# Optimization experiments

Measured on AMD Instinct MI355X. Metric: run time of the kernel, lower is better.

Reference implementation:

```python
import jax, jax.numpy as jnp
from jax import lax
import numpy as np

D_MODEL = 1024
BATCH = 16
SEQ = 2048
DEPTH = 4

GRID_W = 64
CTX_LEN = 256

MLA_HEADS = 8
MLA_Q_LORA = 384
MLA_KV_LORA = 256
MLA_NOPE = 64
MLA_ROPE = 32
MLA_V = 64
MLA_WIDTH = MLA_HEADS * MLA_V
ROPE_BASE = 10000.0
Q_BLOCK = 128

CONV_WIDTH = 512
CONV_K = 3

RW_HEADS = 8
RW_HEAD = 64
RW_WIDTH = RW_HEADS * RW_HEAD
RW_DECAY_LORA = 64
RW_ICLR_LORA = 64
RW_GATE_LORA = 128
RW_GN_EPS = 64e-5
RW_IN = 3 * RW_WIDTH + 2 * RW_DECAY_LORA + 2 * RW_ICLR_LORA + RW_GATE_LORA

N_BRANCH = 3
IN_SPLITS = (MLA_Q_LORA, MLA_KV_LORA, MLA_ROPE, CONV_WIDTH, CONV_WIDTH, CONV_WIDTH, RW_IN, N_BRANCH * D_MODEL)
D_IN = MLA_Q_LORA + MLA_KV_LORA + MLA_ROPE + 3 * CONV_WIDTH + RW_IN + N_BRANCH * D_MODEL

D_FF = -(-(8 * D_MODEL) // (3 * 256)) * 256

LN_EPS = 1e-5
RMS_EPS = 1e-6


F32 = jnp.float32


def _split(x, sizes):
    offs = np.cumsum(sizes)[:-1].tolist()
    return jnp.split(x, offs, axis=-1)


def layer_norm(x, g, b):
    xf = x.astype(F32)
    mu = jnp.mean(xf, -1, keepdims=True)
    var = jnp.mean(jnp.square(xf - mu), -1, keepdims=True)
    return ((xf - mu) * lax.rsqrt(var + LN_EPS) * g + b).astype(x.dtype)


def rms_norm(x, g):
    xf = x.astype(F32)
    return (xf * lax.rsqrt(jnp.mean(jnp.square(xf), -1, keepdims=True) + RMS_EPS) * g).astype(x.dtype)


def modulate(x, shift, scale):
    return x * (1.0 + scale) + shift


def axial_rope_angles(seq_len):
    rows = seq_len // GRID_W
    row = jnp.repeat(jnp.arange(rows), GRID_W).astype(F32)
    col = jnp.tile(jnp.arange(GRID_W), rows).astype(F32)
    axis_dim = MLA_ROPE // 2
    inv = ROPE_BASE ** (-jnp.arange(0, axis_dim, 2, dtype=F32) / axis_dim)
    return row[:, None] * inv, col[:, None] * inv


def _rot(x, ang):
    x1, x2 = jnp.split(x, 2, axis=-1)
    cos, sin = jnp.cos(ang).astype(x.dtype), jnp.sin(ang).astype(x.dtype)
    return jnp.concatenate([x1 * cos - x2 * sin, x1 * sin + x2 * cos], axis=-1)


def axial_rope(x, ang_row, ang_col):
    extra = (1,) * (x.ndim - 3)
    ar = ang_row.reshape(ang_row.shape[0], *extra, ang_row.shape[-1])
    ac = ang_col.reshape(ang_col.shape[0], *extra, ang_col.shape[-1])
    xr, xc = jnp.split(x, 2, axis=-1)
    return jnp.concatenate([_rot(xr, ar), _rot(xc, ac)], axis=-1)


def mla_project(cq, ckv, krope, q_norm, w_uq, kv_norm, w_ukv, angles):
    B, T, _ = cq.shape
    q = (rms_norm(cq, q_norm) @ w_uq).reshape(B, T, MLA_HEADS, MLA_NOPE + MLA_ROPE)
    kv = (rms_norm(ckv, kv_norm) @ w_ukv).reshape(B, T, MLA_HEADS, MLA_NOPE + MLA_V)
    q_nope, q_rope = q[..., :MLA_NOPE], q[..., MLA_NOPE:]
    k_nope, v = kv[..., :MLA_NOPE], kv[..., MLA_NOPE:]
    if angles is not None:
        q_rope = axial_rope(q_rope, *angles)
        krope = axial_rope(krope, *angles)
    k_rope = jnp.broadcast_to(krope[:, :, None, :], (B, T, MLA_HEADS, MLA_ROPE))
    return (jnp.concatenate([q_nope, q_rope], -1), jnp.concatenate([k_nope, k_rope], -1), v)


def attention(q, k, v):
    s = jnp.einsum('bqhd,bkhd->bhqk', q, k, preferred_element_type=F32) * (MLA_NOPE + MLA_ROPE) ** -0.5
    p = jax.nn.softmax(s, axis=-1).astype(v.dtype)
    return jnp.einsum('bhqk,bkhd->bqhd', p, v)


def blocked_attention(q, k, v):
    B, T, H, D = q.shape
    nb = T // Q_BLOCK
    qb = q.reshape(B, nb, Q_BLOCK, H, D).swapaxes(0, 1)
    ob = lax.map(lambda qi: attention(qi, k, v), qb)
    return ob.swapaxes(0, 1).reshape(B, T, H * v.shape[-1])


def _pad_seq(u):
    return jnp.pad(u, ((0, 0), (1, 1), (0, 0)))


def short_conv(h, gate_b, gate_c, w):
    up = _pad_seq(gate_c * h)
    return gate_b * (up[:, :-2] * w[0] + up[:, 1:-1] * w[1] + up[:, 2:] * w[2])


def _heads(t):
    return t.reshape(*t.shape[:-1], RW_HEADS, RW_HEAD)


def rwkv_features(part, mu, w0, w_up, a0, a_up, g_up, k_k, k_a):
    B, T, _ = part.shape
    up = _pad_seq(part)
    part = part + (0.5 * (up[:, :-2] + up[:, 2:]) - part) * mu
    r, k, v, wd, ad, gd = _split(part, (RW_WIDTH, RW_WIDTH, RW_WIDTH, 2 * RW_DECAY_LORA, 2 * RW_ICLR_LORA, RW_GATE_LORA))
    wd = wd.reshape(B, T, 2, RW_DECAY_LORA)
    ad = ad.reshape(B, T, 2, RW_ICLR_LORA)
    w_log = -jax.nn.softplus(-(w0 + jnp.einsum('btzl,zlc->btzc', jnp.tanh(wd), w_up))) - 0.5
    decay = jnp.exp(-jnp.exp(w_log.astype(F32)))
    a = jax.nn.sigmoid(a0 + jnp.einsum('btzl,zlc->btzc', ad, a_up))
    g = jax.nn.sigmoid(gd) @ g_up
    kkf = _heads(k * k_k).astype(F32)
    kk = kkf * lax.rsqrt(jnp.maximum(jnp.sum(jnp.square(kkf), -1, keepdims=True), 1e-24))
    k_dir = k[:, :, None, :] * (1.0 + (a - 1.0) * k_a)
    return (r, k, v, g, kk, decay, a, k_dir)


def wkv_scan(state, r, w, k, v, kk, a, reverse):
    xs = tuple(jnp.moveaxis(t.astype(F32), 1, 0) for t in (r, w, k, v, kk, a))

    def step(S, inp):
        r_t, w_t, k_t, v_t, kk_t, a_t = inp
        s_kk = jnp.einsum('bhvk,bhk->bhv', S, kk_t)
        S = S * w_t[:, :, None, :] - s_kk[..., None] * (kk_t * a_t)[:, :, None, :] + v_t[..., None] * k_t[:, :, None, :]
        return S, jnp.einsum('bhvk,bhk->bhv', S, r_t)

    S, ys = lax.scan(step, state, xs, reverse=reverse)
    return S, jnp.moveaxis(ys, 0, 1)


def wkv_direction(state, feats, z, reverse):
    r, k, v, g, kk, decay, a, k_dir = feats
    return wkv_scan(state, _heads(r), _heads(decay[:, :, z]), _heads(k_dir[:, :, z]), _heads(v), kk,
                    _heads(a[:, :, z]), reverse)


def rwkv_readout(y, feats, r_k, gn_g, gn_b):
    r, k, v, g = feats[:4]
    B, T = r.shape[:2]
    mu = jnp.mean(y, -1, keepdims=True)
    var = jnp.mean(jnp.square(y - mu), -1, keepdims=True)
    yn = ((y - mu) * lax.rsqrt(var + RW_GN_EPS)).reshape(B, T, RW_WIDTH) * gn_g + gn_b
    bonus = jnp.sum(_heads(r * k * r_k).astype(F32), -1, keepdims=True) * _heads(v).astype(F32)
    return ((yn + bonus.reshape(B, T, RW_WIDTH)) * g).astype(r.dtype)


def gated_merge(gate_logits, br_a, br_b, br_c):
    gates = jax.nn.sigmoid(gate_logits).reshape(*gate_logits.shape[:-1], N_BRANCH, D_MODEL)
    return gates[..., 0, :] * br_a + gates[..., 1, :] * br_b + gates[..., 2, :] * br_c


def swiglu(h, w13, w2):
    u, gt = jnp.split(h @ w13, 2, axis=-1)
    return (jax.nn.silu(u) * gt) @ w2


def setup_inputs(seed: int = 0) -> dict:
    key = jax.random.key(seed)
    ks = iter(jax.random.split(key, 40))
    L, D = DEPTH, D_MODEL
    beta = (8.0 * DEPTH) ** -0.25

    def nrm(shape, scale):
        return jax.random.normal(next(ks), shape, F32) * scale

    return {
        "x": nrm((BATCH, SEQ, D), 1.0),
        "c": nrm((BATCH, D), 1.0),
        "ctx": nrm((BATCH, CTX_LEN, D), 1.0),
        "c_ctx": nrm((D,), 1.0),
        "mod_w": nrm((L, D, 6 * D), 0.5 * D ** -0.5),
        "mod_b": nrm((L, 6 * D), 0.02),
        "w_in": nrm((L, D, D_IN), D ** -0.5),
        "q_norm": 1.0 + nrm((L, MLA_Q_LORA), 0.02),
        "w_uq": nrm((L, MLA_Q_LORA, MLA_HEADS * (MLA_NOPE + MLA_ROPE)), MLA_Q_LORA ** -0.5),
        "kv_norm": 1.0 + nrm((L, MLA_KV_LORA), 0.02),
        "w_ukv": nrm((L, MLA_KV_LORA, MLA_HEADS * (MLA_NOPE + MLA_V)), MLA_KV_LORA ** -0.5),
        "w_o_attn": nrm((L, MLA_WIDTH, D), MLA_WIDTH ** -0.5),
        "conv_w": nrm((L, CONV_K, CONV_WIDTH), CONV_K ** -0.5),
        "w_o_conv": nrm((L, CONV_WIDTH, D), CONV_WIDTH ** -0.5),
        "rw_mu": jax.random.uniform(next(ks), (L, RW_IN), F32),
        "rw_w0": jax.random.uniform(next(ks), (L, 2, RW_WIDTH), F32, -6.0, 1.0),
        "rw_w_up": nrm((L, 2, RW_DECAY_LORA, RW_WIDTH), 0.1),
        "rw_a0": nrm((L, 2, RW_WIDTH), 0.5),
        "rw_a_up": nrm((L, 2, RW_ICLR_LORA, RW_WIDTH), RW_ICLR_LORA ** -0.5),
        "rw_g_up": nrm((L, RW_GATE_LORA, RW_WIDTH), RW_GATE_LORA ** -0.5),
        "rw_k_k": 0.85 + nrm((L, RW_WIDTH), 0.02),
        "rw_k_a": 1.0 + nrm((L, RW_WIDTH), 0.02),
        "rw_r_k": nrm((L, RW_WIDTH), 0.1),
        "rw_gn_g": 1.0 + nrm((L, RW_WIDTH), 0.02),
        "rw_gn_b": nrm((L, RW_WIDTH), 0.02),
        "w_o_rwkv": nrm((L, RW_WIDTH, D), RW_WIDTH ** -0.5),
        "w_out": nrm((L, D, D), beta * D ** -0.5),
        "ln1_g": 1.0 + nrm((L, D), 0.02),
        "ln1_b": nrm((L, D), 0.02),
        "ffn_w13": nrm((L, D, 2 * D_FF), D ** -0.5),
        "ffn_w2": nrm((L, D_FF, D), beta * D_FF ** -0.5),
        "ln2_g": 1.0 + nrm((L, D), 0.02),
        "ln2_b": nrm((L, D), 0.02),
    }


def reference(x, c, ctx, c_ctx, mod_w, mod_b, w_in, q_norm, w_uq, kv_norm, w_ukv, w_o_attn,
              conv_w, w_o_conv, rw_mu, rw_w0, rw_w_up, rw_a0, rw_a_up, rw_g_up, rw_k_k, rw_k_a,
              rw_r_k, rw_gn_g, rw_gn_b, w_o_rwkv, w_out, ln1_g, ln1_b, ffn_w13, ffn_w2, ln2_g, ln2_b):
    B, T, _ = x.shape
    angles = axial_rope_angles(T)
    alpha = (2.0 * DEPTH) ** 0.25
    s_lat = jax.nn.silu(c)
    s_ctx = jax.nn.silu(c_ctx)
    xc = ctx
    for l in range(DEPTH):
        last = l == DEPTH - 1
        sh1, sc1, g1, sh2, sc2, g2 = jnp.split((s_lat @ mod_w[l] + mod_b[l])[:, None, :], 6, axis=-1)
        csh1, csc1, cg1, csh2, csc2, cg2 = jnp.split(s_ctx @ mod_w[l] + mod_b[l], 6, axis=-1)

        cq_l, ckv_l, kr_l, ch_l, cb_l, cc_l, rw_l, gt_l = _split(modulate(x, sh1, sc1) @ w_in[l], IN_SPLITS)
        cq_c, ckv_c, kr_c, ch_c, cb_c, cc_c, rw_c, gt_c = _split(modulate(xc, csh1, csc1) @ w_in[l], IN_SPLITS)

        q_l, k_l, v_l = mla_project(cq_l, ckv_l, kr_l, q_norm[l], w_uq[l], kv_norm[l], w_ukv[l], angles)
        q_c, k_c, v_c = mla_project(cq_c, ckv_c, kr_c, q_norm[l], w_uq[l], kv_norm[l], w_ukv[l], None)
        att_l = blocked_attention(q_l, jnp.concatenate([k_c, k_l], 1), jnp.concatenate([v_c, v_l], 1))

        rw_par = (rw_mu[l], rw_w0[l], rw_w_up[l], rw_a0[l], rw_a_up[l], rw_g_up[l], rw_k_k[l], rw_k_a[l])
        feats_c = rwkv_features(rw_c, *rw_par)
        feats_l = rwkv_features(rw_l, *rw_par)
        zero_state = jnp.zeros((B, RW_HEADS, RW_HEAD, RW_HEAD), F32)
        sf_c, yf_c = wkv_direction(zero_state, feats_c, 0, False)
        sb_c, yb_c = wkv_direction(zero_state, feats_c, 1, True)
        _, yf_l = wkv_direction(sf_c, feats_l, 0, False)
        _, yb_l = wkv_direction(sb_c, feats_l, 1, True)
# ... rest of the reference not shown
```

## Files before the change

kernel.hip:

```cpp
#include <hip/hip_runtime.h>
#include <hip/hip_cooperative_groups.h>
#include <cstdio>
#include <cstdint>
namespace cg = cooperative_groups;

typedef unsigned short bf16_t;
typedef short bf16x8 __attribute__((ext_vector_type(8)));
typedef float f32x4 __attribute__((ext_vector_type(4)));

#ifndef PROBE_MASK
#define PROBE_MASK 0
#endif
constexpr int BATCH = 16, SEQ = 2048, CTXL = 256, DM = 1024, DEPTH = 4, DFF = 2816, DIN = 7200;
constexpr int TPB = SEQ + CTXL;
constexpr int MROWS = BATCH * TPB;
constexpr int NTHREADS = 512;
constexpr int LDS_BYTES = 152 * 1024;
constexpr float ALPHA = 1.681792830507429f;
constexpr float QSCALE = 0.10206207261596575f * 1.4426950408889634f;

constexpr size_t WO_IN = 0;
constexpr size_t WO_UQ = WO_IN + (size_t)7296 * 1024;
constexpr size_t WO_UKV = WO_UQ + (size_t)768 * 384;
constexpr size_t WO_OA = WO_UKV + (size_t)1024 * 256;
// ... 196 lines not shown
    issue(0, 0);
    asm volatile("s_waitcnt vmcnt(0)" ::: "memory");
    __builtin_amdgcn_s_barrier();
    asm volatile("" ::: "memory");
    for (int kt = 0; kt < nk; ++kt) {
        if (!late && kt + 1 < nk) issue(kt + 1, (kt + 1) & 1);
        const unsigned char* As = lds + (kt & 1) * STAGE;
        const unsigned char* Bs = As + 256 * 128;
#pragma unroll
        for (int ks = 0; ks < 2; ++ks) {
            if (ks == 1 && late && kt + 1 < nk) issue(kt + 1, (kt + 1) & 1);
            bf16x8 af[8], bfr[4];
            const int co = ((ks * 4 + fq) ^ sz) * 16;
#pragma unroll
            for (int m = 0; m < 8; ++m) af[m] = *(const bf16x8*)(As + (wr * 128 + m * 16 + fr) * 128 + co);
#pragma unroll
            for (int n = 0; n < 4; ++n) bfr[n] = *(const bf16x8*)(Bs + (wc * 64 + n * 16 + fr) * 128 + co);
#pragma unroll
            for (int m = 0; m < 8; ++m)
#pragma unroll
                for (int n = 0; n < 4; ++n) acc[m][n] = __builtin_amdgcn_mfma_f32_16x16x32_bf16(bfr[n], af[m], acc[m][n], 0, 0, 0);
        }
        asm volatile("s_waitcnt vmcnt(0) lgkmcnt(0)" ::: "memory");
        __builtin_amdgcn_s_barrier();
        asm volatile("" ::: "memory");
    }
}
struct Seg { const bf16_t* A; const bf16_t* Bt; int lda, a_kstep, ldb, nk; };
template <int MT, int SWAPMODE>
__device__ __forceinline__ void gemm_stream(f32x4 (&acc)[MT][4], const Seg& cur, const Seg& nxt, bool has_next, bool first, int& st,
                                            unsigned char* lds, int tid) {
    constexpr int BMr = 64 * MT;
    constexpr int STAGE = (BMr + 128) * 128;
    constexpr int NL = MT + 2;
    const int wid = __builtin_amdgcn_readfirstlane(tid >> 6), lane = tid & 63, wr = wid >> 1, wc = wid & 1, fr = lane & 15, fq = lane >> 4;
    const int lrow = 8 * wid + (lane >> 3);
    const int lch = (lane & 7) ^ ((4 * wid + (lane >> 4)) & 7);
    const bf16_t* apc = cur.A + (size_t)lrow * cur.lda + lch * 8;
    const bf16_t* bpc = cur.Bt + (size_t)lrow * cur.ldb + lch * 8;
    const bf16_t* apn = nxt.A + (size_t)lrow * nxt.lda + lch * 8;
    const bf16_t* bpn = nxt.Bt + (size_t)lrow * nxt.ldb + lch * 8;
    auto issue = [&](const bf16_t* ap, const bf16_t* bp, int lda, int ldb, int koffa, int koffb, int slot) {
        unsigned char* base = lds + slot * STAGE + wid * 1024;
#pragma unroll
        for (int i = 0; i < MT; ++i)
            __builtin_amdgcn_global_load_lds((const GLB_AS unsigned*)(ap + (size_t)i * 64 * lda + koffa), (LDS_AS unsigned*)(base + i * 8192), 16, 0, 0);
#pragma unroll
        for (int i = 0; i < 2; ++i)
            __builtin_amdgcn_global_load_lds((const GLB_AS unsigned*)(bp + (size_t)i * 64 * ldb + koffb), (LDS_AS unsigned*)(base + (BMr + i * 64) * 128), 16, 0, 0);
    };
    const bool sw = (SWAPMODE == 1) || (SWAPMODE == 2 && wc == 0);
    const int sz = fr >> 1;
    const bool late = wid >= 4;
    const int nk = cur.nk;
    int s0 = st;
    if (first) {
        const int s1 = s0 == 2 ? 0 : s0 + 1;
        issue(apc, bpc, cur.lda, cur.ldb, 0, 0, s0);
        issue(apc, bpc, cur.lda, cur.ldb, cur.a_kstep, 64, s1);
        asm volatile("s_waitcnt vmcnt(%0)" ::"n"(NL) : "memory");
        __builtin_amdgcn_s_barrier();
        asm volatile("" ::: "memory");
    }
    for (int kt = 0; kt < nk; ++kt) {
        const int s2 = s0 >= 1 ? s0 - 1 : 2;
        const int idx = kt + 2;
        const bool incur = idx < nk, doi = incur || has_next;
        if (!late && doi) { if (incur) issue(apc, bpc, cur.lda, cur.ldb, idx * cur.a_kstep, idx * 64, s2); else issue(apn, bpn, nxt.lda, nxt.ldb, (idx - nk) * nxt.a_kstep, (idx - nk) * 64, s2); }
        const unsigned char* As = lds + s0 * STAGE;
        const unsigned char* Bs = As + BMr * 128;
#pragma unroll
        for (int ks = 0; ks < 2; ++ks) {
            bf16x8 af[MT], bfr[4];
            const int co = ((ks * 4 + fq) ^ sz) * 16;
#pragma unroll
            for (int m = 0; m < MT; ++m) af[m] = *(const bf16x8*)(As + (wr * 16 * MT + m * 16 + fr) * 128 + co);
#pragma unroll
            for (int n = 0; n < 4; ++n) bfr[n] = *(const bf16x8*)(Bs + (wc * 64 + n * 16 + fr) * 128 + co);
            if (sw) {
#pragma unroll
                for (int m = 0; m < MT; ++m)
#pragma unroll
                    for (int n = 0; n < 4; ++n) acc[m][n] = __builtin_amdgcn_mfma_f32_16x16x32_bf16(bfr[n], af[m], acc[m][n], 0, 0, 0);
            } else {
#pragma unroll
                for (int m = 0; m < MT; ++m)
#pragma unroll
                    for (int n = 0; n < 4; ++n) acc[m][n] = __builtin_amdgcn_mfma_f32_16x16x32_bf16(af[m], bfr[n], acc[m][n], 0, 0, 0);
            }
        }
        if (late && doi) { if (incur) issue(apc, bpc, cur.lda, cur.ldb, idx * cur.a_kstep, idx * 64, s2); else issue(apn, bpn, nxt.lda, nxt.ldb, (idx - nk) * nxt.a_kstep, (idx - nk) * 64, s2); }
        if (doi) asm volatile("s_waitcnt vmcnt(%0) lgkmcnt(0)" ::"n"(NL) : "memory");
        else asm volatile("s_waitcnt vmcnt(0) lgkmcnt(0)" ::: "memory");
        __builtin_amdgcn_s_barrier();
        asm volatile("" ::: "memory");
        s0 = s0 == 2 ? 0 : s0 + 1;
    }
    st = s0;
}
__device__ __forceinline__ void gemm_stream256(f32x4 (&acc)[8][4], const Seg& cur, const Seg& nxt, bool has_next, bool first, int& st, unsigned char* lds, int tid) {
    constexpr int STAGE = 512 * 128;
    const int wid = __builtin_amdgcn_readfirstlane(tid >> 6), lane = tid & 63, wr = wid >> 2, wc = wid & 3, fr = lane & 15, fq = lane >> 4;
    const int lrow = 8 * wid + (lane >> 3);
    const int lch = (lane & 7) ^ ((4 * wid + (lane >> 4)) & 7);
    const bf16_t* apc = cur.A + (size_t)lrow * cur.lda + lch * 8;
    const bf16_t* bpc = cur.Bt + (size_t)lrow * cur.ldb + lch * 8;
    const bf16_t* apn = nxt.A + (size_t)lrow * nxt.lda + lch * 8;
    const bf16_t* bpn = nxt.Bt + (size_t)lrow * nxt.ldb + lch * 8;
    auto issue = [&](const bf16_t* ap, const bf16_t* bp, int lda, int ldb, int koff, int slot) {
        unsigned char* base = lds + slot * STAGE + wid * 1024;
#pragma unroll
        for (int i = 0; i < 4; ++i)
            __builtin_amdgcn_global_load_lds((const GLB_AS unsigned*)(ap + (size_t)i * 64 * lda + koff), (LDS_AS unsigned*)(base + i * 8192), 16, 0, 0);
#pragma unroll
        for (int i = 0; i < 4; ++i)
            __builtin_amdgcn_global_load_lds((const GLB_AS unsigned*)(bp + (size_t)i * 64 * ldb + koff), (LDS_AS unsigned*)(base + (256 + i * 64) * 128), 16, 0, 0);
    };
    const int sz = fr >> 1;
    const bool late = wid >= 4;
    const int nk = cur.nk;
    int s0 = st;
    if (first) {
        issue(apc, bpc, cur.lda, cur.ldb, 0, s0);
        asm volatile("s_waitcnt vmcnt(0)" ::: "memory");
        __builtin_amdgcn_s_barrier();
        asm volatile("" ::: "memory");
    }
    for (int kt = 0; kt < nk; ++kt) {
        const int idx = kt + 1;
        const bool incur = idx < nk, doi = incur || has_next;
        if (!late && doi) { if (incur) issue(apc, bpc, cur.lda, cur.ldb, idx * 64, s0 ^ 1); else issue(apn, bpn, nxt.lda, nxt.ldb, 0, s0 ^ 1); }
        const unsigned char* As = lds + s0 * STAGE;
        const unsigned char* Bs = As + 256 * 128;
#pragma unroll
        for (int ks = 0; ks < 2; ++ks) {
            if (ks == 1 && late && doi) { if (incur) issue(apc, bpc, cur.lda, cur.ldb, idx * 64, s0 ^ 1); else issue(apn, bpn, nxt.lda, nxt.ldb, 0, s0 ^ 1); }
            bf16x8 af[8], bfr[4];
            const int co = ((ks * 4 + fq) ^ sz) * 16;
#pragma unroll
            for (int m = 0; m < 8; ++m) af[m] = *(const bf16x8*)(As + (wr * 128 + m * 16 + fr) * 128 + co);
#pragma unroll
            for (int n = 0; n < 4; ++n) bfr[n] = *(const bf16x8*)(Bs + (wc * 64 + n * 16 + fr) * 128 + co);
#pragma unroll
            for (int m = 0; m < 8; ++m)
#pragma unroll
                for (int n = 0; n < 4; ++n) acc[m][n] = __builtin_amdgcn_mfma_f32_16x16x32_bf16(bfr[n], af[m], acc[m][n], 0, 0, 0);
        }
        asm volatile("s_waitcnt vmcnt(0) lgkmcnt(0)" ::: "memory");
        __builtin_amdgcn_s_barrier();
        asm volatile("" ::: "memory");
        s0 ^= 1;
    }
    st = s0;
}
template <int MT> __device__ __forceinline__ void zero_acc(f32x4 (&acc)[MT][4]) {
#pragma unroll
    for (int m = 0; m < MT; ++m)
#pragma unroll
        for (int n = 0; n < 4; ++n) acc[m][n] = (f32x4){0.f, 0.f, 0.f, 0.f};
}
__device__ __forceinline__ void tile_mn(int t, int nN, int& mt, int& nt) { const int per = 16 * nN, g = t / per, w = t % per; mt = g * 16 + (w & 15); nt = w >> 4; }

__device__ __forceinline__ int rowmap(int mode, int n) {
    if (mode == 1) return n < 672 ? n : n + 96;
    if (mode == 2) return n < DFF ? ((n >> 5) * 64 + (n & 31)) : (((n - DFF) >> 5) * 64 + 32 + ((n - DFF) & 31));
    return n;
}
__device__ __forceinline__ void convert_T(const float* __restrict__ src, int K, int N, bf16_t* __restrict__ dst, int mode, const float* __restrict__ ks, unsigned char* lds, int rot) {
    float* tile = (float*)lds;
    const int ntk = K / 64, ntn = (N + 63) / 64, tid = ltid();
    const int start = (blockIdx.x + gridDim.x - (rot % gridDim.x)) % gridDim.x;
    for (int t = start; t < ntk * ntn; t += gridDim.x) {
        const int tk = t % ntk, tn = t / ntk, k0 = tk * 64, n0 = tn * 64;
#pragma unroll
        for (int i = 0; i < 8; ++i) {
            const int kl = (tid >> 6) + 8 * i, nl = tid & 63, n = n0 + nl;
            tile[kl * 65 + nl] = n < N ? src[(size_t)(k0 + kl) * N + n] : 0.f;
        }
        __syncthreads();
        const int kp = (tid & 31) * 2;
        float s0 = 1.f, s1 = 1.f;
        if (ks) { s0 = ks[k0 + kp]; s1 = ks[k0 + kp + 1]; }
#pragma unroll
        for (int i = 0; i < 4; ++i) {
            const int nl = (tid >> 5) + 16 * i, n = n0 + nl;
            if (n < N) *(unsigned*)(dst + (size_t)rowmap(mode, n) * K + k0 + kp) = pk_bf16(tile[kp * 65 + nl] * s0, tile[(kp + 1) * 65 + nl] * s1);
        }
        __syncthreads();
    }
}
__device__ __forceinline__ void convert_layer(const Params& pin, int l, unsigned char* lds) {
    const Params p = launder(pin); l = launder_i(l);
    bf16_t* W = (bf16_t*)(p.ws + OFF_W);
    convert_T(p.w_in + (size_t)l * DM * DIN, DM, DIN, W + WO_IN, 1, nullptr, lds, 0);
    convert_T(p.ffn_w13 + (size_t)l * DM * 2 * DFF, DM, 2 * DFF, W + WO_13, 2, nullptr, lds, 40);
    convert_T(p.ffn_w2 + (size_t)l * DFF * DM, DFF, DM, W + WO_2, 0, nullptr, lds, 80);
    convert_T(p.w_out + (size_t)l * DM * DM, DM, DM, W + WO_OUT, 0, nullptr, lds, 120);
    convert_T(p.w_o_attn + (size_t)l * 512 * DM, 512, DM, W + WO_OA, 0, nullptr, lds, 136);
    convert_T(p.w_o_conv + (size_t)l * 512 * DM, 512, DM, W + WO_OC, 0, nullptr, lds, 8);
    convert_T(p.w_o_rwkv + (size_t)l * 512 * DM, 512, DM, W + WO_OR, 0, nullptr, lds, 136 + 8);
    convert_T(p.w_uq + (size_t)l * 384 * 768, 384, 768, W + WO_UQ, 0, p.q_norm + l * 384, lds, 16);
    convert_T(p.w_ukv + (size_t)l * 256 * 1024, 256, 1024, W + WO_UKV, 0, p.kv_norm + l * 256, lds, 88);
    for (int z = 0; z < 2; ++z) {
        convert_T(p.rw_w_up + ((size_t)l * 2 + z) * 64 * 512, 64, 512, W + WO_UP + (size_t)z * 512 * 64, 0, nullptr, lds, 152 + 8 * z);
        convert_T(p.rw_a_up + ((size_t)l * 2 + z) * 64 * 512, 64, 512, W + WO_AUP + (size_t)z * 512 * 64, 0, nullptr, lds, 168 + 8 * z);
    }
    convert_T(p.rw_g_up + (size_t)l * 128 * 512, 128, 512, W + WO_GUP, 0, nullptr, lds, 184);
}

__device__ __forceinline__ void modv_phase(const Params& pin, unsigned char* lds) {
    const Params p = launder(pin);
    float* s = (float*)lds;
    float* red = s + 17 * 1024;
    const int tid = ltid(), wid = tid >> 6, lane = tid & 63;
    for (int i = tid; i < 17 * 1024; i += NTHREADS) { const int r = i >> 10, k = i & 1023; const float v = r < 16 ? p.c[r * 1024 + k] : p.c_ctx[k]; s[i] = siluf_(v); }
    __syncthreads();
    float* modv = (float*)(p.ws + OFF_MODV);
    for (int g = blockIdx.x; g < 4 * 96; g += gridDim.x) {
        const int l = g / 96, n = (g % 96) * 64 + lane;
        const float* w = p.mod_w + (size_t)l * 1024 * 6144 + n;
        float acc[17];
#pragma unroll
        for (int r = 0; r < 17; ++r) acc[r] = 0.f;
        const int kb = wid * 128;
        for (int k = kb; k < kb + 128; k += 4) {
            const float w0 = w[(size_t)k * 6144], w1 = w[(size_t)(k + 1) * 6144], w2 = w[(size_t)(k + 2) * 6144], w3 = w[(size_t)(k + 3) * 6144];
#pragma unroll
            for (int r = 0; r < 17; ++r) { const f32x4 sv = *(const f32x4*)(s + r * 1024 + k); acc[r] += sv[0] * w0 + sv[1] * w1 + sv[2] * w2 + sv[3] * w3; }
        }
#pragma unroll
        for (int r = 0; r < 17; ++r) red[(wid * 17 + r) * 64 + lane] = acc[r];
        __syncthreads();
        for (int i = tid; i < 17 * 64; i += NTHREADS) {
            const int r = i >> 6, c = i & 63; float v = 0.f;
#pragma unroll
            for (int w8 = 0; w8 < 8; ++w8) v += red[(w8 * 17 + r) * 64 + c];
            const int nn = (g % 96) * 64 + c;
            modv[((size_t)l * 17 + r) * 6144 + nn] = v + p.mod_b[l * 6144 + nn];
        }
        __syncthreads();
    }
    if (blockIdx.x == gridDim.x - 1) {
        float* rope = (float*)(p.ws + OFF_ROPE);
        for (int i = tid; i < 512; i += NTHREADS) {
            const int pos = i >> 3, f = i & 7;
            const float inv = exp2f(-(float)f * (13.287712379549449f / 8.0f));
            const float ang = (float)pos * inv;
            rope[i * 2] = cosf(ang); rope[i * 2 + 1] = sinf(ang);
        }
    }
}

__device__ __forceinline__ void xmod0_phase(const Params& pin) {
    const Params p = launder(pin);
    const int tid = ltid(), wid = tid >> 6, lane = tid & 63;
    bf16_t* xm = (bf16_t*)(p.ws + OFF_R6);
    for (int row = blockIdx.x * 8 + wid; row < MROWS; row += gridDim.x * 8) {
        const int b = row / TPB, pp = row % TPB;
        const float* xp = x_rd(p, true, b, pp);
        const float* mv = modv_ptr(p, 0, b, pp);
#pragma unroll
        for (int i = 0; i < 4; ++i) {
            const int c = i * 256 + lane * 4;
            const f32x4 v = *(const f32x4*)(xp + c), sh = *(const f32x4*)(mv + c), sc = *(const f32x4*)(mv + 1024 + c);
            uint2 o; o.x = pk_bf16(v[0] * (1.f + sc[0]) + sh[0], v[1] * (1.f + sc[1]) + sh[1]); o.y = pk_bf16(v[2] * (1.f + sc[2]) + sh[2], v[3] * (1.f + sc[3]) + sh[3]);
            *(uint2*)(xm + (size_t)row * 1024 + c) = o;
        }
    }
}

__device__ __forceinline__ void p1_phase(const Params& pin, unsigned char* lds) {
    const Params p = launder(pin); const int tid = ltid();
    const bf16_t* A = (const bf16_t*)(p.ws + OFF_R6);
    const bf16_t* W = (const bf16_t*)(p.ws + OFF_W) + WO_IN;
    const int lane = tid & 63, wid = tid >> 6, wr = wid >> 2, wc = wid & 3, fr = lane & 15, fq = lane >> 4;
    auto seg = [&](int t) { int mt, nt; tile_mn(t, 17, mt, nt); Seg g; g.A = A + (size_t)mt * 256 * 1024; g.Bt = W + (size_t)nt * 256 * 1024; g.lda = 1024; g.a_kstep = 64; g.ldb = 1024; g.nk = 16; return g; };
    int st = 0; bool first = true;
    for (int t = blockIdx.x; t < 144 * 17; t += gridDim.x) {
        int mt, nt; tile_mn(t, 17, mt, nt);
        const int tn = t + gridDim.x; const bool hn = tn < 144 * 17;
        f32x4 acc[8][4]; zero_acc<8>(acc);
        gemm_stream256(acc, seg(t), seg(hn ? tn : t), hn, first, st, lds, tid); first = false;
        bf16_t* dst; int ld, cb, lim;
        if (nt < 3) { dst = (bf16_t*)(p.ws + OFF_R1); ld = 672; cb = nt * 256; lim = 672; }
        else if (nt < 9) { dst = (bf16_t*)(p.ws + OFF_R2); ld = 1536; cb = (nt - 3) * 256; lim = 1536; }
        else { dst = (bf16_t*)(p.ws + OFF_R3); ld = 1920; cb = (nt - 9) * 256; lim = 1920; }
#pragma unroll
        for (int m = 0; m < 8; ++m) {
            const size_t row = (size_t)mt * 256 + wr * 128 + m * 16 + fr;
#pragma unroll
            for (int n = 0; n < 4; ++n) {
                const int col = cb + wc * 64 + n * 16 + fq * 4;
                if (col < lim) { uint2 o; o.x = pk_bf16(acc[m][n][0], acc[m][n][1]); o.y = pk_bf16(acc[m][n][2], acc[m][n][3]); *(uint2*)(dst + row * ld + col) = o; }
            }
        }
    }
}

__device__ __forceinline__ void unpack8(const uint4 u, float (&f)[8]) {
    f[0] = bf_lo(u.x); f[1] = bf_hi(u.x); f[2] = bf_lo(u.y); f[3] = bf_hi(u.y); f[4] = bf_lo(u.z); f[5] = bf_hi(u.z); f[6] = bf_lo(u.w); f[7] = bf_hi(u.w);
}
__device__ __forceinline__ void p2a_phase(const Params& pin, int l) {
    const Params p = launder(pin); l = launder_i(l);
    const int tid = ltid(), wid = tid >> 6, lane = tid & 63;
    const bf16_t* Hm = (const bf16_t*)(p.ws + OFF_R1);
    const bf16_t* Hc = (const bf16_t*)(p.ws + OFF_R2);
// ... 459 lines not shown
    const int kz = fr >> 1, rz = (fr >> 2) & 3;
    issue(0, 0);
    asm volatile("s_waitcnt vmcnt(0)" ::: "memory");
    __builtin_amdgcn_s_barrier();
    asm volatile("" ::: "memory");
    for (int t = 0; t < ntile; ++t) {
        if (t + 1 < ntile) issue(t + 1, (t + 1) & 1);
        const unsigned char* Ks = lds + (t & 1) * ATT_STAGE;
        const unsigned char* Rs = Ks + 8192;
        const unsigned char* Vs = Ks + 12288;
        f32x4 sacc[4][2];
#pragma unroll
        for (int km = 0; km < 4; ++km)
#pragma unroll
            for (int nq = 0; nq < 2; ++nq) sacc[km][nq] = (f32x4){0.f, 0.f, 0.f, 0.f};
#pragma unroll
        for (int ks = 0; ks < 3; ++ks)
#pragma unroll
            for (int km = 0; km < 4; ++km) {
                const bf16x8 kf = ks < 2 ? *(const bf16x8*)(Ks + (km * 16 + fr) * 128 + (((ks * 4 + fq) ^ kz) * 16))
                                         : *(const bf16x8*)(Rs + (km * 16 + fr) * 64 + ((fq ^ rz) * 16));
#pragma unroll
                for (int nq = 0; nq < 2; ++nq) sacc[km][nq] = __builtin_amdgcn_mfma_f32_16x16x32_bf16(kf, qf[nq][ks], sacc[km][nq], 0, 0, 0);
            }
        bf16x8 pf[2][2];
#pragma unroll
        for (int nq = 0; nq < 2; ++nq) {
            float mx = -1e30f;
#pragma unroll
            for (int km = 0; km < 4; ++km)
#pragma unroll
                for (int j = 0; j < 4; ++j) mx = fmaxf(mx, sacc[km][nq][j]);
            mx = fqmax(mx);
            const float mnew = fmaxf(mrun[nq], mx);
            const float alpha = __builtin_amdgcn_exp2f(mrun[nq] - mnew);
            mrun[nq] = mnew;
            float ps = 0.f;
#pragma unroll
            for (int km = 0; km < 4; ++km)
#pragma unroll
                for (int j = 0; j < 4; ++j) { const float e = __builtin_amdgcn_exp2f(sacc[km][nq][j] - mnew); sacc[km][nq][j] = e; ps += e; }
            lsum[nq] = lsum[nq] * alpha + ps;
#pragma unroll
            for (int mt = 0; mt < 4; ++mt) oacc[mt][nq] = oacc[mt][nq] * alpha;
#pragma unroll
            for (int kc = 0; kc < 2; ++kc) {
                union { uint4 u; bf16x8 v; } r;
                r.u.x = pk_bf16(sacc[2 * kc][nq][0], sacc[2 * kc][nq][1]); r.u.y = pk_bf16(sacc[2 * kc][nq][2], sacc[2 * kc][nq][3]);
                r.u.z = pk_bf16(sacc[2 * kc + 1][nq][0], sacc[2 * kc + 1][nq][1]); r.u.w = pk_bf16(sacc[2 * kc + 1][nq][2], sacc[2 * kc + 1][nq][3]);
                pf[kc][nq] = r.v;
            }
        }
#pragma unroll
        for (int mt = 0; mt < 4; ++mt)
#pragma unroll
            for (int kc = 0; kc < 2; ++kc) {
                union { uint2 h2[2]; bf16x8 v; } r;
                const unsigned char* vrow = Vs + (mt * 16 + fr) * 128 + (fq & 1) * 8;
                r.h2[0] = *(const uint2*)(vrow + (((4 * kc + (fq >> 1)) ^ kz) * 16));
                r.h2[1] = *(const uint2*)(vrow + (((4 * kc + 2 + (fq >> 1)) ^ kz) * 16));
#pragma unroll
                for (int nq = 0; nq < 2; ++nq) oacc[mt][nq] = __builtin_amdgcn_mfma_f32_16x16x32_bf16(r.v, pf[kc][nq], oacc[mt][nq], 0, 0, 0);
            }
        asm volatile("s_waitcnt vmcnt(0) lgkmcnt(0)" ::: "memory");
        __builtin_amdgcn_s_barrier();
        asm volatile("" ::: "memory");
    }
#pragma unroll
    for (int nq = 0; nq < 2; ++nq) {
        const float inv = 1.0f / fqsum(lsum[nq]);
        bf16_t* orow = Q + (rb + q0 + wid * 32 + nq * 16 + fr) * 768 + h * 96;
#pragma unroll
        for (int mt = 0; mt < 4; ++mt) {
            uint2 o; o.x = pk_bf16(oacc[mt][nq][0] * inv, oacc[mt][nq][1] * inv); o.y = pk_bf16(oacc[mt][nq][2] * inv, oacc[mt][nq][3] * inv);
            if (do_write) *(uint2*)(orow + mt * 16 + fq * 4) = o;
        }
    }
}

__device__ __forceinline__ void p3_phase(const Params& pin, int l, unsigned char* lds) {
    const Params p = launder(pin); l = launder_i(l);
    for (int r = 0, nr = launder_i(1 + ((PROBE_MASK >> 1) & 1)); r < nr; ++r)
        for (int u = blockIdx.x; u < 256; u += gridDim.x) scan_unit(p, l, u, lds);
    const int nunits = (l == DEPTH - 1) ? 1024 : 1152;
    for (int r = launder_i(((PROBE_MASK >> 9) & 1) ? 0 : 1); r < 2; ++r)
    for (int u = blockIdx.x; u < nunits; u += gridDim.x) {
        if (u < 1024) { const int bh = u >> 3, qt = u & 7; attn_unit(p, bh >> 3, bh & 7, CTXL + qt * 256, TPB, lds, r); }
        else { const int bh = u - 1024; attn_unit(p, bh >> 3, bh & 7, 0, CTXL, lds, r); }
    }
}

__device__ __forceinline__ void p35_phase(const Params& pin, int l, bool skip_ctx, unsigned char* lds) {
    const Params p = launder(pin); l = launder_i(l); const int tid = ltid();
    const bf16_t* SG = (const bf16_t*)(p.ws + OFF_SG);
    const bf16_t* W = (const bf16_t*)(p.ws + OFF_W) + WO_GUP;
    const bf16_t* YF = (const bf16_t*)(p.ws + OFF_YF);
    const bf16_t* YB = (const bf16_t*)(p.ws + OFF_YB);
    const bf16_t* Hr = (const bf16_t*)(p.ws + OFF_R3);
    bf16_t* RWO = (bf16_t*)(p.ws + OFF_RWO);
    const float* mu = p.rw_mu + (size_t)l * 1920;
    const int lane = tid & 63, wid = tid >> 6, wr = wid >> 1, wc = wid & 1, fr = lane & 15, fq = lane >> 4;
    float* gt = (float*)lds;
    constexpr int GP = 132;
    for (int t = blockIdx.x; t < 288 * 4; t += gridDim.x) {
        int mt, nt; tile_mn(t, 4, mt, nt);
        if (skip_ctx && (mt % 18) < 2) continue;
        f32x4 acc[2][4]; zero_acc<2>(acc);
        gemm_mainloop<2, 1>(acc, SG + (size_t)mt * 128 * 128, 128, 64, W + (size_t)nt * 128 * 128, 128, 2, lds, tid);
#pragma unroll
        for (int m = 0; m < 2; ++m)
#pragma unroll
            for (int n = 0; n < 4; ++n) *(f32x4*)(gt + (wr * 32 + m * 16 + fr) * GP + wc * 64 + n * 16 + fq * 4) = acc[m][n];
        __syncthreads();
        const int pp0 = (mt % 18) * 128;
#pragma unroll 1
        for (int it = 0; it < 4; ++it) {
            const int item = tid + it * NTHREADS, lrow = item >> 4, cg = item & 15, pp = pp0 + lrow;
            const size_t row = (size_t)mt * 128 + lrow;
            const int C = nt * 128 + cg * 8;
            const bool hp = (pp != 0 && pp != CTXL), hn = (pp != CTXL - 1 && pp != TPB - 1);
            const bf16_t* hr = Hr + row * 1920;
            float yf[8], yb[8], r8[8], k8[8], v8[8];
            unpack8(*(const uint4*)(YF + row * 512 + C), yf); unpack8(*(const uint4*)(YB + row * 512 + C), yb);
            shift8(hr, hp, hn, C, mu, r8); shift8(hr, hp, hn, 512 + C, mu, k8); shift8(hr, hp, hn, 1024 + C, mu, v8);
            const float* rkp = p.rw_r_k + (size_t)l * 512 + C;
            float s1 = 0.f, bs = 0.f;
#pragma unroll
            for (int i = 0; i < 8; ++i) { yf[i] += yb[i]; s1 += yf[i]; bs += r8[i] * k8[i] * rkp[i]; }
            s1 = red8(s1); bs = red8(bs);
            const float mean = s1 * (1.0f / 64.0f);
            float s2 = 0.f;
#pragma unroll
            for (int i = 0; i < 8; ++i) { const float d = yf[i] - mean; s2 += d * d; }
            s2 = red8(s2);
            const float rstd = rsqrtf(s2 * (1.0f / 64.0f) + 64e-5f);
            const float* ggp = p.rw_gn_g + (size_t)l * 512 + C; const float* gbp = p.rw_gn_b + (size_t)l * 512 + C;
            const f32x4 g0 = *(const f32x4*)(gt + lrow * GP + cg * 8), g1 = *(const f32x4*)(gt + lrow * GP + cg * 8 + 4);
            float o[8];
#pragma unroll
            for (int i = 0; i < 8; ++i) o[i] = ((yf[i] - mean) * rstd * ggp[i] + gbp[i] + bs * v8[i]) * (i < 4 ? g0[i] : g1[i - 4]);
            uint4 ov; ov.x = pk_bf16(o[0], o[1]); ov.y = pk_bf16(o[2], o[3]); ov.z = pk_bf16(o[4], o[5]); ov.w = pk_bf16(o[6], o[7]);
            *(uint4*)(RWO + row * 512 + C) = ov;
        }
        __syncthreads();
    }
}

__device__ __forceinline__ void p4_phase(const Params& pin, bool skip_ctx, unsigned char* lds) {
    const Params p = launder(pin); const int tid = ltid();
    const bf16_t* XM = (const bf16_t*)(p.ws + OFF_R6);
    const bf16_t* W = (const bf16_t*)(p.ws + OFF_W);
    bf16_t* MG = (bf16_t*)(p.ws + OFF_MRG);
    const int lane = tid & 63, wid = tid >> 6, wr = wid >> 1, wc = wid & 1, fr = lane & 15, fq = lane >> 4;
    auto seg = [&](int t, int j) {
        int mt, nt; tile_mn(t, 8, mt, nt);
        const int i = j >> 1; Seg g;
        if (!(j & 1)) { g.A = XM + (size_t)mt * 128 * 1024; g.lda = 1024; g.a_kstep = 64; g.Bt = W + WO_IN + (size_t)(4224 + i * 1024 + nt * 128) * 1024; g.ldb = 1024; g.nk = 16; }
        else {
            if (i == 0) { g.A = (const bf16_t*)(p.ws + OFF_Q) + (size_t)mt * 128 * 768; g.lda = 768; g.a_kstep = 96; g.Bt = W + WO_OA; }
            else if (i == 1) { g.A = (const bf16_t*)(p.ws + OFF_R5) + (size_t)mt * 128 * 512; g.lda = 512; g.a_kstep = 64; g.Bt = W + WO_OC; }
            else { g.A = (const bf16_t*)(p.ws + OFF_RWO) + (size_t)mt * 128 * 512; g.lda = 512; g.a_kstep = 64; g.Bt = W + WO_OR; }
            g.Bt += (size_t)nt * 128 * 512; g.ldb = 512; g.nk = 8;
        }
        return g;
    };
    auto valid = [&](int t) { int mt, nt; tile_mn(t, 8, mt, nt); return !(skip_ctx && (mt % 18) < 2); };
    auto nextv = [&](int t) { while (t < 288 * 8 && !valid(t)) t += gridDim.x; return t; };
    int st = 0; bool first = true;
    for (int t = nextv(blockIdx.x); t < 288 * 8;) {
        int mt, nt; tile_mn(t, 8, mt, nt);
        const int tn = nextv(t + gridDim.x); const bool hn = tn < 288 * 8;
        f32x4 mg[2][4]; zero_acc<2>(mg);
        for (int i = 0; i < 3; ++i) {
            f32x4 g[2][4]; zero_acc<2>(g);
            gemm_stream<2, 1>(g, seg(t, 2 * i), seg(t, 2 * i + 1), true, first, st, lds, tid); first = false;
            f32x4 a[2][4]; zero_acc<2>(a);
            const bool lastseg = (i == 2);
            gemm_stream<2, 1>(a, seg(t, 2 * i + 1), lastseg ? seg(hn ? tn : t, 0) : seg(t, 2 * i + 2), lastseg ? hn : true, false, st, lds, tid);
#pragma unroll
            for (int m = 0; m < 2; ++m)
#pragma unroll
                for (int n = 0; n < 4; ++n)
#pragma unroll
                    for (int j = 0; j < 4; ++j) mg[m][n][j] += sigmoidf_(g[m][n][j]) * a[m][n][j];
        }
#pragma unroll
        for (int m = 0; m < 2; ++m) {
            const size_t row = (size_t)mt * 128 + wr * 32 + m * 16 + fr;
#pragma unroll
            for (int n = 0; n < 4; ++n) {
                uint2 o; o.x = pk_bf16(mg[m][n][0], mg[m][n][1]); o.y = pk_bf16(mg[m][n][2], mg[m][n][3]);
                *(uint2*)(MG + row * 1024 + nt * 128 + wc * 64 + n * 16 + fq * 4) = o;
            }
        }
        t = tn;
    }
}

template <int MT>
__device__ __forceinline__ void resid_tile(const Params& p, int l, const bf16_t* A, int lda, int nk, const bf16_t* Wt, int ldb, int goff, bool x_from_input,
                                           const float* lng, const float* lnb, int row0, int nt, unsigned char* lds, int tid) {
    const int lane = tid & 63, wid = tid >> 6, wr = wid >> 1, wc = wid & 1, fr = lane & 15, fq = lane >> 4;
    f32x4 acc[MT][4]; zero_acc<MT>(acc);
    gemm_mainloop<MT, 1>(acc, A + (size_t)row0 * lda, lda, 64, Wt + (size_t)nt * 128 * ldb, ldb, nk, lds, tid);
    const int b = row0 / TPB, pp0 = row0 % TPB;
    const float* gv = modv_ptr(p, l, b, pp0) + goff;
    const float* stats = (const float*)(p.ws + OFF_STATS);
#pragma unroll
    for (int m = 0; m < MT; ++m) {
        const int lr = wr * 16 * MT + m * 16 + fr, pp = pp0 + lr;
        const float* xi = x_rd(p, x_from_input, b, pp);
        float* xo = x_wr(p, b, pp);
        float mean = 0.f, rstd = 1.f;
        if (!x_from_input) { const size_t row = (size_t)row0 + lr; mean = stats[row * 2]; rstd = stats[row * 2 + 1]; }
#pragma unroll
        for (int n = 0; n < 4; ++n) {
            const int col = nt * 128 + wc * 64 + n * 16 + fq * 4;
            f32x4 xv = *(const f32x4*)(xi + col); const f32x4 g4 = *(const f32x4*)(gv + col);
            if (!x_from_input) {
                const f32x4 lg = *(const f32x4*)(lng + col), lb = *(const f32x4*)(lnb + col);
#pragma unroll
                for (int j = 0; j < 4; ++j) xv[j] = (xv[j] - mean) * rstd * lg[j] + lb[j];
            }
            f32x4 o;
#pragma unroll
            for (int j = 0; j < 4; ++j) o[j] = ALPHA * xv[j] + g4[j] * acc[m][n][j];
            *(f32x4*)(xo + col) = o;
        }
    }
}
__device__ __forceinline__ void resid_gemm_phase(const Params& pin, int l, size_t a_off, int lda, int nk, size_t w_off, int ldb, int goff, bool x_from_input, const float* lng, const float* lnb, bool skip_ctx, unsigned char* lds) {
    const Params p = launder(pin); l = launder_i(l);
    const int tid = ltid();
    const bf16_t* A = (const bf16_t*)(p.ws + a_off);
    const bf16_t* Wt = (const bf16_t*)(p.ws + OFF_W) + w_off;
    const int nfull = (gridDim.x == 256) ? 1024 : 144 * 8;
    for (int t = blockIdx.x; t < nfull; t += gridDim.x) {
        int mt, nt; tile_mn(t, 8, mt, nt);
        if (skip_ctx && (mt % 9) == 0) continue;
        resid_tile<4>(p, l, A, lda, nk, Wt, ldb, goff, x_from_input, lng, lnb, mt * 256, nt, lds, tid);
    }
    if (nfull == 1024) {
        int mt, nt; tile_mn(1024 + (blockIdx.x >> 1), 8, mt, nt);
        if (!(skip_ctx && (mt % 9) == 0)) resid_tile<2>(p, l, A, lda, nk, Wt, ldb, goff, x_from_input, lng, lnb, mt * 256 + (blockIdx.x & 1) * 128, nt, lds, tid);
    }
}

__device__ __forceinline__ void ln_phase(const Params& pin, const float* g, const float* bta, int lmod, int shoff, bool write_xmod, bool write_x, bool skip_ctx) {
    const Params p = launder(pin); lmod = launder_i(lmod);
    const int tid = ltid(), wid = tid >> 6, lane = tid & 63;
    bf16_t* xm = (bf16_t*)(p.ws + OFF_R6);
    float* stats = (float*)(p.ws + OFF_STATS);
    for (int row = blockIdx.x * 8 + wid; row < MROWS; row += gridDim.x * 8) {
        const int b = row / TPB, pp = row % TPB;
        if (skip_ctx && pp < CTXL) continue;
        float* xp = x_wr(p, b, pp);
        f32x4 v[4];
        float s = 0.f;
#pragma unroll
        for (int i = 0; i < 4; ++i) { v[i] = *(const f32x4*)(xp + i * 256 + lane * 4); s += (v[i][0] + v[i][1]) + (v[i][2] + v[i][3]); }
        const float mean = wave_sum(s) * (1.0f / 1024.0f);
        float q = 0.f;
#pragma unroll
        for (int i = 0; i < 4; ++i)
#pragma unroll
            for (int j = 0; j < 4; ++j) { const float d = v[i][j] - mean; q += d * d; }
        const float rstd = rsqrtf(wave_sum(q) * (1.0f / 1024.0f) + 1e-5f);
        if (lane == 0) { stats[(size_t)row * 2] = mean; stats[(size_t)row * 2 + 1] = rstd; }
        const float* mv = write_xmod ? modv_ptr(p, lmod, b, pp) + shoff : nullptr;
#pragma unroll
        for (int i = 0; i < 4; ++i) {
            const int c = i * 256 + lane * 4;
            const f32x4 g4 = *(const f32x4*)(g + c), b4 = *(const f32x4*)(bta + c);
            f32x4 o;
#pragma unroll
            for (int j = 0; j < 4; ++j) o[j] = (v[i][j] - mean) * rstd * g4[j] + b4[j];
            if (write_x) *(f32x4*)(xp + c) = o;
            if (write_xmod) {
                const f32x4 sh = *(const f32x4*)(mv + c), sc = *(const f32x4*)(mv + 1024 + c);
                uint2 ov; ov.x = pk_bf16(o[0] * (1.f + sc[0]) + sh[0], o[1] * (1.f + sc[1]) + sh[1]); ov.y = pk_bf16(o[2] * (1.f + sc[2]) + sh[2], o[3] * (1.f + sc[3]) + sh[3]);
                *(uint2*)(xm + (size_t)row * 1024 + c) = ov;
            }
        }
    }
}

__device__ __forceinline__ void p7_phase(const Params& pin, bool skip_ctx, unsigned char* lds) {
    const Params p = launder(pin); const int tid = ltid();
    const bf16_t* A = (const bf16_t*)(p.ws + OFF_R6);
    const bf16_t* W = (const bf16_t*)(p.ws + OFF_W) + WO_13;
    bf16_t* HF = (bf16_t*)(p.ws + OFF_HF);
    const int lane = tid & 63, wid = tid >> 6, wr = wid >> 2, wc = wid & 3, fr = lane & 15, fq = lane >> 4;
    auto seg = [&](int t) { int mt, nt; tile_mn(t, 22, mt, nt); Seg g; g.A = A + (size_t)mt * 256 * 1024; g.Bt = W + (size_t)nt * 256 * 1024; g.lda = 1024; g.a_kstep = 64; g.ldb = 1024; g.nk = 16; return g; };
    auto valid = [&](int t) { int mt, nt; tile_mn(t, 22, mt, nt); return !(skip_ctx && (mt % 9) == 0); };
    auto nextv = [&](int t) { while (t < 144 * 22 && !valid(t)) t += gridDim.x; return t; };
    int st = 0; bool first = true;
    for (int t = nextv(blockIdx.x); t < 144 * 22;) {
        int mt, nt; tile_mn(t, 22, mt, nt);
        const int tn = nextv(t + gridDim.x); const bool hn = tn < 144 * 22;
        f32x4 acc[8][4]; zero_acc<8>(acc);
        gemm_stream256(acc, seg(t), seg(hn ? tn : t), hn, first, st, lds, tid); first = false;
        const int G = nt * 4 + wc;
#pragma unroll
        for (int m = 0; m < 8; ++m) {
            const size_t row = (size_t)mt * 256 + wr * 128 + m * 16 + fr;
#pragma unroll
            for (int n = 0; n < 2; ++n) {
                float o[4];
#pragma unroll
                for (int j = 0; j < 4; ++j) o[j] = siluf_(acc[m][n][j]) * acc[m][n + 2][j];
                uint2 ov; ov.x = pk_bf16(o[0], o[1]); ov.y = pk_bf16(o[2], o[3]);
                *(uint2*)(HF + row * DFF + G * 32 + n * 16 + fq * 4) = ov;
            }
        }
        t = tn;
    }
}

__global__ void __launch_bounds__(NTHREADS) fwd_megakernel(Params p) {
    extern __shared__ __attribute__((aligned(16))) unsigned char lds[];
    cg::grid_group grid = cg::this_grid();
    unsigned* gbar = (unsigned*)(p.ws + OFF_BAR); unsigned epoch = 0;
#define GSYNC() grid_barrier(gbar, epoch)
    if (p.ws == nullptr) grid.sync();
    modv_phase(p, lds);
    convert_layer(p, 0, lds);
    {
        bf16_t* Wm = (bf16_t*)(p.ws + OFF_W) + WO_IN + (size_t)672 * 1024;
        for (int i = blockIdx.x * NTHREADS + threadIdx.x; i < 96 * 1024 / 2; i += gridDim.x * NTHREADS) ((unsigned*)Wm)[i] = 0u;
    }
    GSYNC();
    xmod0_phase(p);
    GSYNC();
#pragma unroll 1
    for (int l = 0; l < DEPTH; ++l) {
        const bool last = (l == DEPTH - 1);
        for (int r = 0, nr = launder_i(1 + ((PROBE_MASK >> 2) & 1)); r < nr; ++r) p1_phase(p, lds);
        GSYNC();
        for (int r = 0, nr = launder_i(1 + ((PROBE_MASK >> 3) & 1)); r < nr; ++r) p2a_phase(p, l);
        GSYNC();
        for (int r = 0, nr = launder_i(1 + ((PROBE_MASK >> 4) & 1)); r < nr; ++r) p2b_phase(p, l, lds);
        GSYNC();
        p3_phase(p, l, lds);
        GSYNC();
        for (int r = 0, nr = launder_i(1 + ((PROBE_MASK >> 5) & 1)); r < nr; ++r) p35_phase(p, l, last, lds);
        GSYNC();
        for (int r = 0, nr = launder_i(1 + ((PROBE_MASK >> 6) & 1)); r < nr; ++r) p4_phase(p, last, lds);
        GSYNC();
// ... 43 lines not shown
```

Before: 12.91 ms.

## Compute all three gate GEMMs in one pass sharing the A tile

Adds a gate3 GEMM that loads the XM A tile once per k-step and multiplies it against all three gate weight slices, so the three gate projections are computed together instead of re-streaming A three times. The gate sigmoids are stored packed as fp16 to save registers, and the branch projections now run through the plain mainloop. This drops the cross-tile prefetch pipeline (gemm_stream) that overlapped loading the next segment or tile, and the fp16 gate storage adds a small rounding loss.

```diff
diff --git a/kernel.hip b/kernel.hip
--- a/kernel.hip
+++ b/kernel.hip
@@ -372,6 +372,55 @@
         s0 ^= 1;
     }
     st = s0;
+}
+__device__ __forceinline__ void gemm_gate3(f32x4 (&g)[3][2][4], const bf16_t* __restrict__ A, const bf16_t* __restrict__ Bt0, int nk, unsigned char* lds, int tid) {
+    constexpr int STAGE = 512 * 128;
+    const int wid = __builtin_amdgcn_readfirstlane(tid >> 6), lane = tid & 63, wr = wid >> 1, wc = wid & 1, fr = lane & 15, fq = lane >> 4;
+    const int lrow = 8 * wid + (lane >> 3);
+    const int lch = (lane & 7) ^ ((4 * wid + (lane >> 4)) & 7);
+    const unsigned loff = (unsigned)(lrow * 1024 + lch * 8);
+    auto issue = [&](int kt, int stg) {
+        unsigned char* base = lds + stg * STAGE + wid * 1024;
+#pragma unroll
+        for (int i = 0; i < 2; ++i)
+            __builtin_amdgcn_global_load_lds((const GLB_AS unsigned*)((A + (size_t)i * 64 * 1024 + (size_t)kt * 64) + loff), (LDS_AS unsigned*)(base + i * 8192), 16, 0, 0);
+#pragma unroll
+        for (int j = 0; j < 6; ++j)
+            __builtin_amdgcn_global_load_lds((const GLB_AS unsigned*)((Bt0 + ((size_t)(j >> 1) * 1024 + (j & 1) * 64) * 1024 + (size_t)kt * 64) + loff), (LDS_AS unsigned*)(base + (128 + j * 64) * 128), 16, 0, 0);
+    };
+    const int sz = fr >> 1;
+    const bool late = wid >= 4;
+    issue(0, 0);
+    asm volatile("s_waitcnt vmcnt(0)" ::: "memory");
+    __builtin_amdgcn_s_barrier();
+    asm volatile("" ::: "memory");
+    for (int kt = 0; kt < nk; ++kt) {
+        if (!late && kt + 1 < nk) issue(kt + 1, (kt + 1) & 1);
+        const unsigned char* As = lds + (kt & 1) * STAGE;
+        const unsigned char* Bs = As + 128 * 128;
+#pragma unroll
+        for (int ks = 0; ks < 2; ++ks) {
+            if (ks == 1 && late && kt + 1 < nk) issue(kt + 1, (kt + 1) & 1);
+            const int co = ((ks * 4 + fq) ^ sz) * 16;
+            bf16x8 af[2];
+#pragma unroll
+            for (int m = 0; m < 2; ++m) af[m] = *(const bf16x8*)(As + (wr * 32 + m * 16 + fr) * 128 + co);
+#pragma unroll
+            for (int i = 0; i < 3; ++i) {
+                bf16x8 bfr[4];
+#pragma unroll
+                for (int n = 0; n < 4; ++n) bfr[n] = *(const bf16x8*)(Bs + (i * 128 + wc * 64 + n * 16 + fr) * 128 + co);
+#pragma unroll
+                for (int m = 0; m < 2; ++m)
+#pragma unroll
+                    for (int n = 0; n < 4; ++n) g[i][m][n] = __builtin_amdgcn_mfma_f32_16x16x32_bf16(bfr[n], af[m], g[i][m][n], 0, 0, 0);
+                if (i < 2) __builtin_amdgcn_sched_barrier(0);
+            }
+        }
+        asm volatile("s_waitcnt vmcnt(0) lgkmcnt(0)" ::: "memory");
+        __builtin_amdgcn_s_barrier();
+        asm volatile("" ::: "memory");
+    }
 }
 template <int MT> __device__ __forceinline__ void zero_acc(f32x4 (&acc)[MT][4]) {
 #pragma unroll
@@ -1137,37 +1186,42 @@
     const bf16_t* W = (const bf16_t*)(p.ws + OFF_W);
     bf16_t* MG = (bf16_t*)(p.ws + OFF_MRG);
     const int lane = tid & 63, wid = tid >> 6, wr = wid >> 1, wc = wid & 1, fr = lane & 15, fq = lane >> 4;
-    auto seg = [&](int t, int j) {
+    for (int t = blockIdx.x; t < 288 * 8; t += gridDim.x) {
         int mt, nt; tile_mn(t, 8, mt, nt);
-        const int i = j >> 1; Seg g;
-        if (!(j & 1)) { g.A = XM + (size_t)mt * 128 * 1024; g.lda = 1024; g.a_kstep = 64; g.Bt = W + WO_IN + (size_t)(4224 + i * 1024 + nt * 128) * 1024; g.ldb = 1024; g.nk = 16; }
-        else {
-            if (i == 0) { g.A = (const bf16_t*)(p.ws + OFF_Q) + (size_t)mt * 128 * 768; g.lda = 768; g.a_kstep = 96; g.Bt = W + WO_OA; }
-            else if (i == 1) { g.A = (const bf16_t*)(p.ws + OFF_R5) + (size_t)mt * 128 * 512; g.lda = 512; g.a_kstep = 64; g.Bt = W + WO_OC; }
-            else { g.A = (const bf16_t*)(p.ws + OFF_RWO) + (size_t)mt * 128 * 512; g.lda = 512; g.a_kstep = 64; g.Bt = W + WO_OR; }
-            g.Bt += (size_t)nt * 128 * 512; g.ldb = 512; g.nk = 8;
-        }
-        return g;
-    };
-    auto valid = [&](int t) { int mt, nt; tile_mn(t, 8, mt, nt); return !(skip_ctx && (mt % 18) < 2); };
-    auto nextv = [&](int t) { while (t < 288 * 8 && !valid(t)) t += gridDim.x; return t; };
-    int st = 0; bool first = true;
-    for (int t = nextv(blockIdx.x); t < 288 * 8;) {
-        int mt, nt; tile_mn(t, 8, mt, nt);
-        const int tn = nextv(t + gridDim.x); const bool hn = tn < 288 * 8;
+        if (skip_ctx && (mt % 18) < 2) continue;
+        f32x4 g[3][2][4];
+#pragma unroll
+        for (int i = 0; i < 3; ++i) zero_acc<2>(g[i]);
+        gemm_gate3(g, XM + (size_t)mt * 128 * 1024, W + WO_IN + (size_t)(4224 + nt * 128) * 1024, 16, lds, tid);
+        typedef __fp16 h16x2 __attribute__((ext_vector_type(2)));
+        h16x2 gp[3][2][4][2];
+#pragma unroll
+        for (int i = 0; i < 3; ++i)
+#pragma unroll
+            for (int m = 0; m < 2; ++m)
+#pragma unroll
+                for (int n = 0; n < 4; ++n) {
+                    gp[i][m][n][0] = __builtin_amdgcn_cvt_pkrtz(sigmoidf_(g[i][m][n][0]), sigmoidf_(g[i][m][n][1]));
+                    gp[i][m][n][1] = __builtin_amdgcn_cvt_pkrtz(sigmoidf_(g[i][m][n][2]), sigmoidf_(g[i][m][n][3]));
+                }
         f32x4 mg[2][4]; zero_acc<2>(mg);
+#pragma unroll 1
         for (int i = 0; i < 3; ++i) {
-            f32x4 g[2][4]; zero_acc<2>(g);
-            gemm_stream<2, 1>(g, seg(t, 2 * i), seg(t, 2 * i + 1), true, first, st, lds, tid); first = false;
+            const bf16_t* Ab; int lda, kst; const bf16_t* Wb;
+            if (i == 0) { Ab = (const bf16_t*)(p.ws + OFF_Q); lda = 768; kst = 96; Wb = W + WO_OA; }
+            else if (i == 1) { Ab = (const bf16_t*)(p.ws + OFF_R5); lda = 512; kst = 64; Wb = W + WO_OC; }
+            else { Ab = (const bf16_t*)(p.ws + OFF_RWO); lda = 512; kst = 64; Wb = W + WO_OR; }
             f32x4 a[2][4]; zero_acc<2>(a);
-            const bool lastseg = (i == 2);
-            gemm_stream<2, 1>(a, seg(t, 2 * i + 1), lastseg ? seg(hn ? tn : t, 0) : seg(t, 2 * i + 2), lastseg ? hn : true, false, st, lds, tid);
+            gemm_mainloop<2, 1>(a, Ab + (size_t)mt * 128 * lda, lda, kst, Wb + (size_t)nt * 128 * 512, 512, 8, lds, tid);
 #pragma unroll
             for (int m = 0; m < 2; ++m)
 #pragma unroll
-                for (int n = 0; n < 4; ++n)
-#pragma unroll
-                    for (int j = 0; j < 4; ++j) mg[m][n][j] += sigmoidf_(g[m][n][j]) * a[m][n][j];
+                for (int n = 0; n < 4; ++n) {
+                    const h16x2 g0 = i == 0 ? gp[0][m][n][0] : (i == 1 ? gp[1][m][n][0] : gp[2][m][n][0]);
+                    const h16x2 g1 = i == 0 ? gp[0][m][n][1] : (i == 1 ? gp[1][m][n][1] : gp[2][m][n][1]);
+                    mg[m][n][0] += (float)g0[0] * a[m][n][0]; mg[m][n][1] += (float)g0[1] * a[m][n][1];
+                    mg[m][n][2] += (float)g1[0] * a[m][n][2]; mg[m][n][3] += (float)g1[1] * a[m][n][3];
+                }
         }
 #pragma unroll
         for (int m = 0; m < 2; ++m) {
@@ -1178,7 +1232,6 @@
                 *(uint2*)(MG + row * 1024 + nt * 128 + wc * 64 + n * 16 + fq * 4) = o;
             }
         }
-        t = tn;
     }
 }
 
```

New measurement: 12.86 ms. Within noise of the previous version (-0.4%).
